# Optimization experiments

Measured on AMD Instinct MI355X. Metric: run time of the kernel, lower is better.

The kernel has to match this reference:

```python
"""Two layers of a hybrid diffusion / flow-matching backbone serving two request groups with the same weights.

Layer 0 (even): RMSNorm + adaLN, then one combined input projection whose columns feed
  mixer A (bidirectional HGRN2 gated linear recurrence, 8 heads, 128x128 state per head and direction) and
  mixer B (chunked gMLP spatial gating, 4 head groups, 128x128 position mixing per group);
  the outputs are concatenated into one output projection; gated residual add.
Layer 1 (odd): RMSNorm + adaLN, then mixer C (FNet-style real 2-D DFT over (positions, channels)
  in 4 channel groups) followed by a linear map; gated residual add.
Every layer: RMSNorm + adaLN, gated ConvFFN (depthwise width-3 centred conv between up-projection
  and SiLU gating); gated residual add. One final RMSNorm.

Group (i), context pass: x_prompt (BATCH, SEQ, D_MODEL) modulated by c_ctx (D_MODEL,); context
  tokens read only context tokens; HGRN2 scans start from zero state.
Group (ii), denoising step: x_sample (DEC_BATCH, DEC_SEQ, D_MODEL) on a grid of width GRID_W,
  modulated by c (DEC_BATCH, D_MODEL); each HGRN2 direction starts from the cached final context
  state of that direction, state_l0_hgrn (DEC_BATCH, 2, A_HEADS, A_DK, A_DV) (axis 1 = forward/backward).

Returns (y_prompt, y_sample, state_l0_hgrn_new):
  y_prompt          (BATCH, SEQ, D_MODEL)
  y_sample          (DEC_BATCH, DEC_SEQ, D_MODEL)
  state_l0_hgrn_new (BATCH, 2, A_HEADS, A_DK, A_DV)  final context scan states of layer 0, [fwd, bwd]
"""
import jax, jax.numpy as jnp
from jax import lax

D_MODEL = 2048
BATCH = 16
SEQ = 256
DEPTH = 2
DEC_BATCH = 8
DEC_SEQ = 1024

GRID_W = 64
A_WIDTH = 1024
A_HEADS = 8
A_DK = A_WIDTH // A_HEADS
A_DV = A_WIDTH // A_HEADS
B_WIDTH = 1024
B_GROUPS = 4
B_CHUNK = 128
C_GROUPS = 4
SCAN_CHUNK = 64
D_FF = 5632
CONV_W = 3
N_HGRN_LAYERS = (DEPTH + 1) // 2
IN_WIDTH_0 = 5 * A_WIDTH + 2 * B_WIDTH
IN_SPLITS = (A_WIDTH, 2 * A_WIDTH, 3 * A_WIDTH, 4 * A_WIDTH, 5 * A_WIDTH, 5 * A_WIDTH + B_WIDTH)
EPS = 1e-6


def _rmsnorm(x, g):
    xf = x.astype(jnp.float32)
    y = xf * lax.rsqrt(jnp.mean(xf * xf, axis=-1, keepdims=True) + EPS)
    return (y * g.astype(jnp.float32)).astype(x.dtype)


def _gla_scan(q, k, v, logf, s0):
    bsz, n, h, _ = q.shape
    dv = v.shape[-1]
    nc = n // SCAN_CHUNK

    def blocks(t):
        return t.reshape(bsz, nc, SCAN_CHUNK, h, t.shape[-1]).transpose(1, 0, 3, 2, 4)

    q, k, v, logf = blocks(q), blocks(k), blocks(v), blocks(logf)
    b = jnp.cumsum(logf, axis=3)
    mid = SCAN_CHUNK // 2
    ref = b[:, :, :, mid - 1:mid, :]
    b_last = b[:, :, :, -1:, :]
    scores = jnp.einsum('nbhik,nbhjk->nbhij', q * jnp.exp(b - ref), k * jnp.exp(ref - b))
    lower = jnp.tril(jnp.ones((SCAN_CHUNK, SCAN_CHUNK), dtype=bool))
    scores = jnp.where(lower, scores, 0.0)
    o_intra = jnp.einsum('nbhij,nbhjv->nbhiv', scores, v)
    q_in = q * jnp.exp(b)
    k_out = k * jnp.exp(b_last - b)
    decay = jnp.exp(b_last[:, :, :, 0, :])

    def step(S, xs):
        qc, kc, vc, dc = xs
        o = jnp.einsum('bhik,bhkv->bhiv', qc, S)
        S = dc[..., None] * S + jnp.einsum('bhjk,bhjv->bhkv', kc, vc)
        return S, o

    s_final, o_inter = lax.scan(step, s0, (q_in, k_out, v, decay))
    o = (o_intra + o_inter).transpose(1, 0, 3, 2, 4).reshape(bsz, n, h, dv)
    return o, s_final


def _mixers_ab(h, w_in, lb_f, lb_b, gnorm, vnorm, ws, bs, w_out, s0):
    bsz, n, _ = h.shape
    f32 = jnp.float32
    proj = h @ w_in
    qa, fzf, fzb, ia, ga, ub, vb = jnp.split(proj, IN_SPLITS, axis=-1)

    def heads(t):
        return t.astype(f32).reshape(bsz, n, A_HEADS, -1)

    q = heads(jax.nn.silu(qa)) * (A_DK ** -0.5)
    v = heads(ia)

    def gates(fz, lb):
        lbh = lb.reshape(A_HEADS, A_DK)
        f = lbh + (1.0 - lbh) * jax.nn.sigmoid(heads(fz))
        return 1.0 - f, jnp.log(f)

    k_f, lf_f = gates(fzf, lb_f)
    k_b, lf_b = gates(fzb, lb_b)
    s0 = s0.astype(f32)
    o_fwd, s_fwd = _gla_scan(q, k_f, v, lf_f, s0[:, 0])
    o_rev, s_bwd = _gla_scan(jnp.flip(q, 1), jnp.flip(k_b, 1), jnp.flip(v, 1), jnp.flip(lf_b, 1), s0[:, 1])
    o_rec = _rmsnorm(o_fwd + jnp.flip(o_rev, 1), gnorm)
    out_a = (o_rec.reshape(bsz, n, A_WIDTH) * jax.nn.silu(ga.astype(f32))).astype(h.dtype)

    u = jax.nn.gelu(ub)
    vv = jax.nn.gelu(vb)
    nck = n // B_CHUNK
    cg = B_WIDTH // B_GROUPS
    vv = _rmsnorm(vv.reshape(bsz, nck, B_CHUNK, B_GROUPS, cg), vnorm.reshape(B_GROUPS, cg))
    mixed = jnp.einsum('gpq,bnqgc->bnpgc', ws, vv) + bs.T[:, :, None]
    out_b = u * mixed.reshape(bsz, n, B_WIDTH)

    out = jnp.concatenate([out_a, out_b], axis=-1) @ w_out
    return out, jnp.stack([s_fwd, s_bwd], axis=1)


def _fourier_mix(h):
    bsz, n, d = h.shape
    hf = h.astype(jnp.float32).reshape(bsz, n, C_GROUPS, d // C_GROUPS)
    return jnp.fft.fftn(hf, axes=(1, 3), norm='ortho').real.reshape(bsz, n, d).astype(h.dtype)


def _conv_ffn(h, w_up, cw, cb, w_down, n_rows):
    bsz, n, _ = h.shape
    up = (h @ w_up).reshape(bsz, n_rows, n // n_rows, 2 * D_FF)
    pad = jnp.pad(up, ((0, 0), (0, 0), (1, 1), (0, 0)))
    conv = pad[:, :, :-2] * cw[0] + pad[:, :, 1:-1] * cw[1] + pad[:, :, 2:] * cw[2] + cb
    gate, val = jnp.split(conv.reshape(bsz, n, 2 * D_FF), 2, axis=-1)
    return (jax.nn.silu(gate) * val) @ w_down


def setup_inputs(seed: int = 0) -> dict:
    key = jax.random.key(seed)
    ks = iter(jax.random.split(key, 48))

    def nrm(shape, scale):
        return scale * jax.random.normal(next(ks), shape, jnp.float32)

    def gain(shape):
        return 1.0 + 0.01 * jax.random.normal(next(ks), shape, jnp.float32)

    d = D_MODEL
    inp = {}
    inp['x_prompt'] = nrm((BATCH, SEQ, d), 1.0)
    inp['x_sample'] = nrm((DEC_BATCH, DEC_SEQ, d), 1.0)
    inp['state_l0_hgrn'] = nrm((DEC_BATCH, 2, A_HEADS, A_DK, A_DV), 0.5)
    inp['c'] = nrm((DEC_BATCH, d), 1.0)
    inp['c_ctx'] = nrm((d,), 1.0)
    inp['mod_w_0'] = nrm((d, 6 * d), 0.5 * d ** -0.5)
    inp['mod_b_0'] = nrm((6 * d,), 0.01)
    inp['norm1_0'] = gain((d,))
    inp['w_in_0'] = nrm((d, IN_WIDTH_0), d ** -0.5)
    inp['hgrn_lb'] = nrm((2, N_HGRN_LAYERS + 1, A_WIDTH), 1.0)
    inp['hgrn_gnorm_0'] = gain((A_DV,))
    inp['gmlp_vnorm_0'] = gain((B_WIDTH,))
    inp['gmlp_ws_0'] = nrm((B_GROUPS, B_CHUNK, B_CHUNK), B_CHUNK ** -0.5)
    inp['gmlp_bs_0'] = nrm((B_GROUPS, B_CHUNK), 0.1)
    inp['w_out_0'] = nrm((A_WIDTH + B_WIDTH, d), (A_WIDTH + B_WIDTH) ** -0.5)
    inp['norm2_0'] = gain((d,))
    inp['ffn_up_0'] = nrm((d, 2 * D_FF), d ** -0.5)
    inp['ffn_conv_w_0'] = nrm((CONV_W, 2 * D_FF), CONV_W ** -0.5)
    inp['ffn_conv_b_0'] = nrm((2 * D_FF,), 0.01)
    inp['ffn_down_0'] = nrm((D_FF, d), D_FF ** -0.5)
    inp['mod_w_1'] = nrm((d, 6 * d), 0.5 * d ** -0.5)
    inp['mod_b_1'] = nrm((6 * d,), 0.01)
    inp['norm1_1'] = gain((d,))
    inp['w_out_1'] = nrm((d, d), d ** -0.5)
    inp['norm2_1'] = gain((d,))
    inp['ffn_up_1'] = nrm((d, 2 * D_FF), d ** -0.5)
    inp['ffn_conv_w_1'] = nrm((CONV_W, 2 * D_FF), CONV_W ** -0.5)
    inp['ffn_conv_b_1'] = nrm((2 * D_FF,), 0.01)
    inp['ffn_down_1'] = nrm((D_FF, d), D_FF ** -0.5)
    inp['final_norm'] = gain((d,))
    return inp


def reference(x_prompt, x_sample, state_l0_hgrn, c, c_ctx,
              mod_w_0, mod_b_0, norm1_0, w_in_0, hgrn_lb, hgrn_gnorm_0, gmlp_vnorm_0, gmlp_ws_0, gmlp_bs_0,
              w_out_0, norm2_0, ffn_up_0, ffn_conv_w_0, ffn_conv_b_0, ffn_down_0,
              mod_w_1, mod_b_1, norm1_1, w_out_1, norm2_1, ffn_up_1, ffn_conv_w_1, ffn_conv_b_1, ffn_down_1,
              final_norm):
    layers = [
        {'mod_w': mod_w_0, 'mod_b': mod_b_0, 'norm1': norm1_0, 'norm2': norm2_0, 'up': ffn_up_0,
         'cw': ffn_conv_w_0, 'cb': ffn_conv_b_0, 'down': ffn_down_0, 'w_in': w_in_0, 'gnorm': hgrn_gnorm_0,
         'vnorm': gmlp_vnorm_0, 'ws': gmlp_ws_0, 'bs': gmlp_bs_0, 'w_out': w_out_0},
        {'mod_w': mod_w_1, 'mod_b': mod_b_1, 'norm1': norm1_1, 'norm2': norm2_1, 'up': ffn_up_1,
         'cw': ffn_conv_w_1, 'cb': ffn_conv_b_1, 'down': ffn_down_1, 'w_out': w_out_1},
    ]
    lb_all = jnp.cumsum(jax.nn.softmax(hgrn_lb.astype(jnp.float32), axis=1), axis=1)

    def run_trunk(x, cond, s0_list, n_rows):
        states = []
        for l in range(DEPTH):
            p = layers[l]
            mod = (jax.nn.silu(cond) @ p['mod_w'] + p['mod_b'])[:, None, :]
            sh1, sc1, g1, sh2, sc2, g2 = jnp.split(mod, 6, axis=-1)
            h = _rmsnorm(x, p['norm1']) * (1.0 + sc1) + sh1
            if l % 2 == 0:
                j = l // 2
                mix, s = _mixers_ab(h, p['w_in'], lb_all[0, j], lb_all[1, j], p['gnorm'], p['vnorm'],
                                    p['ws'], p['bs'], p['w_out'], s0_list[j])
                states.append(s)
            else:
                mix = _fourier_mix(h) @ p['w_out']
            x = x + g1 * mix
            h = _rmsnorm(x, p['norm2']) * (1.0 + sc2) + sh2
            x = x + g2 * _conv_ffn(h, p['up'], p['cw'], p['cb'], p['down'], n_rows)
        return _rmsnorm(x, final_norm), states

    zero_state = jnp.zeros((x_prompt.shape[0], 2, A_HEADS, A_DK, A_DV), jnp.float32)
    y_prompt, ctx_states = run_trunk(x_prompt, c_ctx[None, :], [zero_state] * N_HGRN_LAYERS, 1)
    state_l0_hgrn_new = ctx_states[0].astype(x_prompt.dtype)

    n_rows = x_sample.shape[1] // GRID_W
    y_sample, _ = run_trunk(x_sample, c, [state_l0_hgrn], n_rows)
    return (y_prompt, y_sample, state_l0_hgrn_new)
```

## Files before the change

kernel.hip:

```cpp
#include <hip/hip_runtime.h>
#include <hip/hip_cooperative_groups.h>
#include <cstdio>
#include <cstdint>
namespace cg = cooperative_groups;

#ifndef MK_FUSED
#define MK_FUSED 1
#endif

#define LAS __attribute__((address_space(3)))
typedef unsigned short bf16_t;
typedef short bf16x8 __attribute__((ext_vector_type(8)));
typedef float f32x4 __attribute__((ext_vector_type(4)));
typedef float f32x2 __attribute__((ext_vector_type(2)));
typedef unsigned u32x4 __attribute__((ext_vector_type(4)));
typedef unsigned u32x2 __attribute__((ext_vector_type(2)));

constexpr int D = 2048, T = 12288, TCTX = 4096;
constexpr int DFF = 5632, DFF2 = 11264, INW = 7168, AW = 1024;
constexpr int NPH = 17;
constexpr int NT = 512;

constexpr size_t WS_CTL = 0;
constexpr size_t WS_MOD = 65536;
// ... 31 lines not shown
__device__ __forceinline__ unsigned f2bf(float f) { unsigned u = __builtin_bit_cast(unsigned, f); return (u + 0x7fffu + ((u >> 16) & 1u)) >> 16; }
__device__ __forceinline__ unsigned pk2(float lo, float hi) { unsigned r; asm("v_cvt_pk_bf16_f32 %0, %1, %2" : "=v"(r) : "v"(lo), "v"(hi)); return r; }
__device__ __forceinline__ float bflo(unsigned w) { return __builtin_bit_cast(float, w << 16); }
__device__ __forceinline__ float bfhi(unsigned w) { return __builtin_bit_cast(float, w & 0xffff0000u); }
__device__ __forceinline__ float bf2f(bf16_t b) { return __builtin_bit_cast(float, (unsigned)b << 16); }
__device__ __forceinline__ float wave_sum(float v) {
#pragma unroll
    for (int o = 1; o < 64; o <<= 1) v += __shfl_xor(v, o);
    return v;
}
__device__ __forceinline__ float fast_sigmoid(float x) { return __builtin_amdgcn_rcpf(1.0f + __expf(-x)); }
__device__ __forceinline__ float silu_f(float x) { return x * fast_sigmoid(x); }
__device__ __forceinline__ float gelu_tanh_f(float x) { const float u = 1.5957691216057308f * (x + 0.044715f * x * x * x); return x * fast_sigmoid(u); }
__device__ __forceinline__ int row_bi(int pm) { return pm < 16 ? 0 : 1 + ((pm - 16) >> 2); }
#define LDS_WAIT() asm volatile("s_waitcnt lgkmcnt(0)" ::: "memory")

namespace pg8 {
constexpr int BM = 256, BK = 64, HALF = 128, HTB = HALF * BK * 2, NXCD = 8, WGM = 8;
__device__ __forceinline__ int lds_byte(int r, int c) { const int st = (r >> 4) * 2 + (c >> 5), rr = r & 15, cc = c & 31, ob = rr * 64 + cc * 2; return st * 1024 + (ob ^ (((ob >> 9) & 1) << 5)); }
__device__ __forceinline__ void stage_rc(int b, int& R, int& C) { const int st = b / 1024, sb = b % 1024, swz = sb ^ (((sb >> 9) & 1) << 5); R = (st >> 1) * 16 + swz / 64; C = (st & 1) * 32 + (swz % 64) / 2; }
__device__ __forceinline__ int perm32(int rho) { const int n = rho >> 4, i = rho & 15; return 8 * (i >> 2) + 4 * n + (i & 3); }
__device__ __forceinline__ int permA_conv(int R) { return 8 * (16 * (R >> 6) + (R & 15)) + ((R >> 4) & 3); }

struct Unit { const char* A; const char* B; int e0, e1, e2, e3; };

__device__ __forceinline__ void tile_order(int L, int nM, int nN, int& pm, int& pn) {
    const int nwg = nM * nN; int wgid = L;
    { const int q = nwg / NXCD, r = nwg % NXCD, xcd = wgid % NXCD, off = wgid / NXCD; wgid = (xcd < r ? xcd * (q + 1) : r * (q + 1) + (xcd - r) * q) + off; }
    const int nig = WGM * nN, gid = wgid / nig, fm = gid * WGM, gsz = (nM - fm) < WGM ? (nM - fm) : WGM;
    pm = fm + ((wgid % nig) % gsz); pn = (wgid % nig) / gsz;
}

template <class Epi, class Sched, bool SP2, int PERMA>
__device__ __forceinline__ void gemm_phase(LAS unsigned char* lds, const int lda, const int ldb, const int nt, const size_t hstepA, const size_t hstepB, const Sched& S, const Epi& E) {
    const int tid = threadIdx.x, wid = __builtin_amdgcn_readfirstlane(tid >> 6), lane = tid & 63, wr = wid >> 2, wc = wid & 3, fr = lane & 15, fq = lane >> 4;
    unsigned voffA[2], voffB[2];
#pragma unroll
    for (int i = 0; i < 2; ++i) { int R, C; stage_rc(tid * 16 + i * 8192, R, C); const int Ra = PERMA ? permA_conv(R) : R; const int Rb = (R & ~31) + perm32(R & 31);
        voffA[i] = (unsigned)(Ra * lda + C) * 2u; voffB[i] = (unsigned)(Rb * ldb + C) * 2u; }
    const size_t kstep = (size_t)(BK * 2);
    const unsigned ldsw = (unsigned)wid * 1024u;
    const int aoff = lds_byte(wr * 64 + fr, fq * 8), boff = lds_byte(wc * 32 + fr, fq * 8);
#define PG8_SA(b, h) (((b) * 2 + (h)) * HTB)
#define PG8_SB(b, h) ((4 + (b) * 2 + (h)) * HTB)
#define PG8_STAGE(bufoff, gbase, voff) do { _Pragma("unroll") for (int _i = 0; _i < 2; ++_i) \
        __builtin_amdgcn_global_load_lds((const unsigned*)((const char*)(gbase) + (voff)[_i]), (LAS unsigned*)(lds + (bufoff) + ldsw + _i * 8192), 16, 0, 0); } while (0)
#define PG8_LDA(dst, b, h) do { _Pragma("unroll") for (int m = 0; m < 4; ++m) _Pragma("unroll") for (int k = 0; k < 2; ++k) dst[m][k] = *(const LAS bf16x8*)(lds + PG8_SA(b, h) + aoff + m * 2048 + k * 1024); } while (0)
#define PG8_LDB(dst, b, h) do { _Pragma("unroll") for (int n = 0; n < 2; ++n) _Pragma("unroll") for (int k = 0; k < 2; ++k) dst[n][k] = *(const LAS bf16x8*)(lds + PG8_SB(b, h) + boff + n * 2048 + k * 1024); } while (0)
#define PG8_MMA(ai, bj, At, Bt) do { __builtin_amdgcn_s_setprio(1); _Pragma("unroll") for (int m = 0; m < 4; ++m) _Pragma("unroll") for (int n = 0; n < 2; ++n) _Pragma("unroll") for (int k = 0; k < 2; ++k) \
        acc[ai][bj][m][n] = __builtin_amdgcn_mfma_f32_16x16x32_bf16(Bt[n][k], At[m][k], acc[ai][bj][m][n], 0, 0, 0); __builtin_amdgcn_s_setprio(0); } while (0)
#define PG8_WAIT_V(n) asm volatile("s_waitcnt vmcnt(" #n ")" ::: "memory")
#define PG8_WAIT_L(n) asm volatile("s_waitcnt lgkmcnt(" #n ")" ::: "memory")
#define PG8_BAR __builtin_amdgcn_s_barrier()
#define PG8_SCHED __builtin_amdgcn_sched_barrier(0)
    Unit cur, nxt; int ui = 0;
    if (!S.next(0, cur)) return;
    f32x4 acc[2][2][4][2];
// ... 3 lines not shown
        for (int b = 0; b < 2; ++b)
#pragma unroll
            for (int m = 0; m < 4; ++m)
#pragma unroll
                for (int n = 0; n < 2; ++n) acc[a][b][m][n] = (f32x4){0.f, 0.f, 0.f, 0.f};
    bf16x8 At[4][2], B0[2][2], B1[2][2];
    const char* cA = cur.A; const char* cB = cur.B;
    if constexpr (SP2) {
        PG8_STAGE(PG8_SB(0, 0), cB, voffB); PG8_STAGE(PG8_SB(0, 1), cB + hstepB, voffB); PG8_STAGE(PG8_SA(0, 0), cA, voffA); PG8_STAGE(PG8_SA(0, 1), cA + hstepA, voffA);
        if (wr == 1) PG8_BAR;
        PG8_WAIT_V(2); PG8_BAR;
        PG8_STAGE(PG8_SB(1, 0), cB + kstep, voffB); PG8_STAGE(PG8_SA(1, 0), cA + kstep, voffA); PG8_STAGE(PG8_SB(1, 1), cB + hstepB + kstep, voffB);
        PG8_WAIT_V(6); PG8_BAR;
    } else {
        PG8_STAGE(PG8_SB(0, 0), cB, voffB); PG8_STAGE(PG8_SA(0, 0), cA, voffA); PG8_STAGE(PG8_SB(0, 1), cB + hstepB, voffB); PG8_STAGE(PG8_SA(0, 1), cA + hstepA, voffA);
        if (wr == 1) PG8_BAR;
        PG8_WAIT_V(4); PG8_BAR;
        PG8_STAGE(PG8_SB(1, 0), cB + kstep, voffB); PG8_STAGE(PG8_SA(1, 0), cA + kstep, voffA); PG8_STAGE(PG8_SB(1, 1), cB + hstepB + kstep, voffB);
        PG8_WAIT_V(6); PG8_BAR;
    }
    for (;;) {
        const bool has_next = S.next(ui + 1, nxt);
        const char* nA = has_next ? nxt.A : cA; const char* nB = has_next ? nxt.B : cB;
        for (int t = 0; t < nt; t += 2) {
            const bool last = (t == nt - 2);
            const char* a1 = cA + (size_t)(t + 1) * kstep;
            const char* a2 = last ? nA : cA + (size_t)(t + 2) * kstep; const char* b2 = last ? nB : cB + (size_t)(t + 2) * kstep;
            const char* a3 = a2 + kstep; const char* b3 = b2 + kstep;
            if constexpr (SP2) {
            PG8_LDB(B0, 0, 0); PG8_LDB(B1, 0, 1); PG8_SCHED; PG8_LDA(At, 0, 0); PG8_STAGE(PG8_SA(1, 1), a1 + hstepA, voffA);
            PG8_WAIT_V(8); PG8_WAIT_L(0); PG8_BAR; PG8_MMA(0, 0, At, B0); PG8_MMA(0, 1, At, B1); PG8_BAR; PG8_SCHED;
            PG8_LDA(At, 0, 1); PG8_STAGE(PG8_SB(0, 0), b2, voffB); PG8_STAGE(PG8_SB(0, 1), b2 + hstepB, voffB); PG8_STAGE(PG8_SA(0, 0), a2, voffA);
            PG8_WAIT_V(8); PG8_WAIT_L(0); PG8_BAR; PG8_MMA(1, 0, At, B0); PG8_MMA(1, 1, At, B1); PG8_BAR; PG8_SCHED;
            PG8_LDB(B0, 1, 0); PG8_LDB(B1, 1, 1); PG8_SCHED; PG8_LDA(At, 1, 0); PG8_STAGE(PG8_SA(0, 1), a2 + hstepA, voffA);
            PG8_WAIT_V(8); PG8_WAIT_L(0); PG8_BAR; PG8_MMA(0, 0, At, B0); PG8_MMA(0, 1, At, B1); PG8_BAR; PG8_SCHED;
            PG8_LDA(At, 1, 1); PG8_STAGE(PG8_SB(1, 0), b3, voffB); PG8_STAGE(PG8_SB(1, 1), b3 + hstepB, voffB); PG8_STAGE(PG8_SA(1, 0), a3, voffA);
            PG8_WAIT_V(8); PG8_WAIT_L(0); PG8_BAR; PG8_MMA(1, 0, At, B0); PG8_MMA(1, 1, At, B1); PG8_BAR; PG8_SCHED;
            } else {
            PG8_LDB(B0, 0, 0); PG8_SCHED; PG8_LDA(At, 0, 0); PG8_STAGE(PG8_SA(1, 1), a1 + hstepA, voffA);
            PG8_WAIT_L(8); PG8_BAR; PG8_WAIT_L(0); PG8_MMA(0, 0, At, B0); PG8_BAR; PG8_SCHED;
            PG8_LDB(B1, 0, 1); PG8_STAGE(PG8_SB(0, 0), b2, voffB);
            PG8_BAR; PG8_WAIT_L(0); PG8_MMA(0, 1, At, B1); PG8_BAR;
            PG8_LDA(At, 0, 1); PG8_STAGE(PG8_SA(0, 0), a2, voffA);
            PG8_BAR; PG8_WAIT_L(0); PG8_MMA(1, 0, At, B0); PG8_BAR; PG8_SCHED;
            PG8_STAGE(PG8_SB(0, 1), b2 + hstepB, voffB);
            PG8_WAIT_V(6); PG8_BAR; PG8_MMA(1, 1, At, B1); PG8_BAR;
            PG8_LDB(B0, 1, 0); PG8_SCHED; PG8_LDA(At, 1, 0); PG8_STAGE(PG8_SA(0, 1), a2 + hstepA, voffA);
            PG8_WAIT_L(8); PG8_BAR; PG8_WAIT_L(0); PG8_MMA(0, 0, At, B0); PG8_BAR; PG8_SCHED;
            PG8_LDB(B1, 1, 1); PG8_STAGE(PG8_SB(1, 0), b3, voffB);
            PG8_BAR; PG8_WAIT_L(0); PG8_MMA(0, 1, At, B1); PG8_BAR;
            PG8_LDA(At, 1, 1); PG8_STAGE(PG8_SA(1, 0), a3, voffA);
            PG8_BAR; PG8_WAIT_L(0); PG8_MMA(1, 0, At, B0); PG8_BAR; PG8_SCHED;
            PG8_STAGE(PG8_SB(1, 1), b3 + hstepB, voffB);
            PG8_WAIT_V(6); PG8_BAR; PG8_MMA(1, 1, At, B1); PG8_BAR;
            }
        }
        if (wr == 0) PG8_BAR;
        E(acc, cur, wr, wc, fr, fq);
        if (!has_next) break;
#pragma unroll
        for (int a = 0; a < 2; ++a)
#pragma unroll
            for (int b = 0; b < 2; ++b)
#pragma unroll
                for (int m = 0; m < 4; ++m)
#pragma unroll
                    for (int n = 0; n < 2; ++n) acc[a][b][m][n] = (f32x4){0.f, 0.f, 0.f, 0.f};
        cur = nxt; cA = nA; cB = nB; ++ui;
        if (wr == 1) PG8_BAR;
    }
    PG8_WAIT_V(0);
    PG8_BAR;
#undef PG8_SA
#undef PG8_SB
#undef PG8_STAGE
#undef PG8_LDA
#undef PG8_LDB
#undef PG8_MMA
#undef PG8_WAIT_V
#undef PG8_WAIT_L
#undef PG8_BAR
#undef PG8_SCHED
}
}
using pg8::Unit;
typedef f32x4 Acc[2][2][4][2];

struct SchedDense {
    int nM, nN, G, c; const char* A; const char* B; size_t astep, bstep; int reps;
    __device__ __forceinline__ bool next(int i, Unit& u) const {
        long L = (long)i * G + c; if (L >= (long)reps * nM * nN) return false; L %= (long)nM * nN;
        int pm, pn; pg8::tile_order((int)L, nM, nN, pm, pn);
        u.A = A + (size_t)pm * astep; u.B = B + (size_t)pn * bstep; u.e0 = pm; u.e1 = pn; u.e2 = 0; u.e3 = 0; return true;
    }
};
struct SchedF1 {
    int G, c; const char* A; const char* B;
    __device__ __forceinline__ bool next(int i, Unit& u) const {
        const long L = (long)i * G + c; if (L >= 16 * 48) return false;
        int pmm, pn; pg8::tile_order((int)L, 16, 48, pmm, pn);
        const int g = pmm >> 2, pmd = pmm & 3;
        u.A = A + (size_t)pmd * 256 * 512 * 2; u.B = B + ((size_t)pn * 256 * D + (size_t)g * 512) * 2; u.e0 = pmd; u.e1 = pn; u.e2 = g; u.e3 = 0; return true;
    }
};
struct SchedF2 {
    int G, c, smp; const char* A; const char* B;
    __device__ __forceinline__ bool next(int i, Unit& u) const {
        const long L = (long)i * G + c;
        if (smp) { if (L >= 256) return false; const int l = (int)L, pn2 = l & 1, pm = (l >> 1) & 3, g = (l >> 3) & 3, s = l >> 5;
            u.A = A + (size_t)pm * 256 * 2048 * 2; u.B = B + (((size_t)(g * 512 + pn2 * 256)) * (2 * T) + 2 * (size_t)(TCTX + 1024 * s)) * 2;
            u.e0 = (TCTX + 1024 * s + 256 * pm) >> 8; u.e1 = g * 2 + pn2; u.e2 = 0; u.e3 = 0; return true; }
        if (L >= 128) return false; const int l = (int)L, pn2 = l & 1, g = (l >> 1) & 3, s = l >> 3;
        u.A = A; u.B = B + (((size_t)(g * 512 + pn2 * 256)) * (2 * T) + 2 * (size_t)(256 * s)) * 2;
        u.e0 = s; u.e1 = g * 2 + pn2; u.e2 = 0; u.e3 = 0; return true;
    }
};

struct EpiInProj {
    bf16_t *Q, *V, *GA, *U, *VV; float* LF; const float* lbraw;
    __device__ __forceinline__ void operator()(Acc& acc, const Unit& u, int wr, int wc, int fr, int fq) const {
        const int pm = u.e0, pn = u.e1, seg = pn >> 2;
        const int row0 = pm * 256 + wr * 64 + fr, cs0 = (pn & 3) * 256 + wc * 32 + 8 * fq;
#pragma unroll
        for (int bj = 0; bj < 2; ++bj) {
            const int col = cs0 + bj * 128;
            if (seg == 1 || seg == 2) {
                const float* l0 = lbraw + (seg - 1) * 2048 + col;
                float lb[8];
#pragma unroll
                for (int j = 0; j < 8; ++j) lb[j] = fast_sigmoid(l0[j] - l0[1024 + j]);
#pragma unroll
                for (int ai = 0; ai < 2; ++ai)
#pragma unroll
                    for (int m = 0; m < 4; ++m) {
                        const int row = row0 + ai * 128 + m * 16;
                        f32x4 o0, o1;
#pragma unroll
// ... 13 lines not shown
#pragma unroll
                            for (int e = 0; e < 4; ++e) { v0[e] = silu_f(v0[e]) * 0.08838834764831845f; v1[e] = silu_f(v1[e]) * 0.08838834764831845f; }
                        } else if (seg == 4) {
#pragma unroll
                            for (int e = 0; e < 4; ++e) { v0[e] = silu_f(v0[e]); v1[e] = silu_f(v1[e]); }
                        } else if (seg >= 5) {
#pragma unroll
                            for (int e = 0; e < 4; ++e) { v0[e] = gelu_tanh_f(v0[e]); v1[e] = gelu_tanh_f(v1[e]); }
                        }
                        u32x4 w; w.x = pk2(v0[0], v0[1]); w.y = pk2(v0[2], v0[3]); w.z = pk2(v1[0], v1[1]); w.w = pk2(v1[2], v1[3]);
                        *(u32x4*)(base + (size_t)row * 1024 + col) = w;
                    }
            }
        }
    }
};
struct EpiResid {
    const float* xin0; const float* xin1; float* xout; const float* gate;
    __device__ __forceinline__ void operator()(Acc& acc, const Unit& u, int wr, int wc, int fr, int fq) const {
        const int pm = u.e0, pn = u.e1;
        const int row0 = pm * 256 + wr * 64 + fr, col0 = pn * 256 + wc * 32 + 8 * fq;
        const float* g = gate + (size_t)row_bi(pm) * 12288 + col0;
        const float* xin = pm < 16 ? xin0 : xin1 - (size_t)TCTX * D;
#pragma unroll
        for (int bj = 0; bj < 2; ++bj) {
            const f32x4 g0 = *(const f32x4*)(g + bj * 128), g1 = *(const f32x4*)(g + bj * 128 + 4);
#pragma unroll
            for (int ai = 0; ai < 2; ++ai)
#pragma unroll
                for (int m = 0; m < 4; ++m) {
                    const size_t off = (size_t)(row0 + ai * 128 + m * 16) * D + col0 + bj * 128;
                    const f32x4 x0 = *(const f32x4*)(xin + off), x1 = *(const f32x4*)(xin + off + 4);
                    *(f32x4*)(xout + off) = x0 + g0 * acc[ai][bj][m][0]; *(f32x4*)(xout + off + 4) = x1 + g1 * acc[ai][bj][m][1];
                }
        }
    }
};
__device__ __forceinline__ float dpp_shr1(float src, float old) { return __builtin_bit_cast(float, __builtin_amdgcn_update_dpp(__builtin_bit_cast(int, old), __builtin_bit_cast(int, src), 0x111, 0xf, 0xf, false)); }
__device__ __forceinline__ float dpp_shl1(float src, float old) { return __builtin_bit_cast(float, __builtin_amdgcn_update_dpp(__builtin_bit_cast(int, old), __builtin_bit_cast(int, src), 0x101, 0xf, 0xf, false)); }
struct EpiConv {
    bf16_t* ACT; const float* cw; const float* cb; LAS float* xch;
    __device__ __forceinline__ void operator()(Acc& acc, const Unit& u, int wr, int wc, int fr, int fq) const {
        const int pm = u.e0, pn = u.e1; const bool ctx = pm < 16;
        LAS float* mine = xch + (wr * 4 + wc) * 64; const LAS float* other = xch + ((wr ^ 1) * 4 + wc) * 64;
        if (wr == 0) { if (fr == 15) {
#pragma unroll
            for (int bj = 0; bj < 2; ++bj)
#pragma unroll
                for (int n = 0; n < 2; ++n) *(LAS f32x4*)(mine + ((bj * 2 + n) * 4 + fq) * 4) = acc[1][bj][3][n]; } }
        else { if (fr == 0) {
#pragma unroll
            for (int bj = 0; bj < 2; ++bj)
#pragma unroll
                for (int n = 0; n < 2; ++n) *(LAS f32x4*)(mine + ((bj * 2 + n) * 4 + fq) * 4) = acc[0][bj][0][n]; } }
        LDS_WAIT(); __builtin_amdgcn_s_barrier(); asm volatile("" ::: "memory");
        const bool zl = !ctx && fr == 8, zr = !ctx && fr == 7;
        const int wcol0 = 128 * pn + 32 * wc + 8 * fq;
// ... 124 lines not shown
        it += NGW; const bool h2 = it < i1 && cvt_pick(a, set, it, cur);
        if (h2) cvt_load(cur, lane, r0);
        cvt_store(nxt, lane, r1, scr);
        if (!h2) break;
    }
}
__device__ __forceinline__ void dft_tables(unsigned char* ws, int gt, int GT) {
    bf16_t* DC = (bf16_t*)(ws + WS_DFTC); bf16_t* D256 = (bf16_t*)(ws + WS_DFT256); bf16_t* D1024 = (bf16_t*)(ws + WS_DFT1024);
    for (int i = gt; i < 1024 * 512; i += GT) { const int r = i >> 9, k = i & 511, c = r & 511; const float ang = 2.0f * (float)((c * k) & 511) * (1.0f / 512.0f);
        const float v = (r < 512 ? cospif(ang) : sinpif(ang)) * 0.04419417382415922f; DC[i] = (bf16_t)f2bf(v); }
    for (int i = gt; i < 256 * 512; i += GT) { const int p = i >> 9, k = i & 511, n = k & 255; const float ang = 2.0f * (float)((p * n) & 255) * (1.0f / 256.0f);
        const float v = (k < 256 ? cospif(ang) : -sinpif(ang)) * 0.0625f; D256[i] = (bf16_t)f2bf(v); }
    for (int i = gt; i < 1024 * 2048; i += GT) { const int p = i >> 11, k = i & 2047, n = k & 1023; const float ang = 2.0f * (float)((p * n) & 1023) * (1.0f / 1024.0f);
        const float v = (k < 1024 ? cospif(ang) : -sinpif(ang)) * 0.03125f; D1024[i] = (bf16_t)f2bf(v); }
}
__device__ __forceinline__ void phase_prologue(KA a, LAS unsigned char* lds, int vcu, int G) {
    const int tid = threadIdx.x, lane = tid & 63, wave = __builtin_amdgcn_readfirstlane(tid >> 6);
    unsigned char* ws = a->ws;
    __syncthreads();
    if (vcu < 192) {
        const int l = vcu / 96, n0 = (vcu % 96) * 128;
        const float* Wm = a->in[l ? 20 : 5]; const float* bm = a->in[l ? 21 : 6];
        LAS float* S = (LAS float*)lds;
        for (int i = tid; i < 2048 * 9; i += NT) { const int k = i / 9, bi = i % 9; const float cv = bi == 0 ? a->in[4][k] : a->in[3][(bi - 1) * 2048 + k]; S[k * 12 + bi] = silu_f(cv); }
        __syncthreads();
        const int l4 = tid & 31, rg = tid >> 5;
        f32x4 accm[9];
#pragma unroll
        for (int bi = 0; bi < 9; ++bi) accm[bi] = (f32x4){0.f, 0.f, 0.f, 0.f};
#pragma unroll 8
        for (int kk = 0; kk < 128; ++kk) {
            const int k = rg + 16 * kk;
            const f32x4 w = *(const f32x4*)(Wm + (size_t)k * 12288 + n0 + 4 * l4);
            const f32x4 s0 = *(const LAS f32x4*)(S + k * 12), s1 = *(const LAS f32x4*)(S + k * 12 + 4); const float s8 = S[k * 12 + 8];
            accm[0] += s0[0] * w; accm[1] += s0[1] * w; accm[2] += s0[2] * w; accm[3] += s0[3] * w;
            accm[4] += s1[0] * w; accm[5] += s1[1] * w; accm[6] += s1[2] * w; accm[7] += s1[3] * w; accm[8] += s8 * w;
        }
        __syncthreads();
        LAS float* red = (LAS float*)lds;
#pragma unroll
        for (int bi = 0; bi < 9; ++bi) *(LAS f32x4*)(red + (rg * 9 + bi) * 128 + 4 * l4) = accm[bi];
        __syncthreads();
        float* MOD = (float*)(ws + WS_MOD) + (size_t)l * 9 * 12288;
        for (int o = tid; o < 9 * 128; o += NT) { const int bi = o >> 7, n = o & 127; float s = bm[n0 + n];
#pragma unroll
            for (int r = 0; r < 16; ++r) s += red[(r * 9 + bi) * 128 + n];
            MOD[(size_t)bi * 12288 + n0 + n] = s; }
// ... 346 lines not shown
#define CAT ((bf16_t*)(ws + WS_CAT))
#define ACT ((bf16_t*)(ws + WS_ACT))
#define PQT ((bf16_t*)(ws + WS_PQT))
#ifndef PHMASK
#define PHMASK 0x1FFFF
#endif
#define IN(k) (((PHMASK >> (k)) & 1) && lo <= (k) && (k) < hi)
#ifndef REPMASK
#define REPMASK 0
#endif
#ifndef REPN
#define REPN 2
#endif
#define REPS(k) for (int rep_ = 0; rep_ < (((REPMASK >> (k)) & 1) ? REPN : 1); ++rep_)
#define SEAM(k) do { if (IN(k) && IN((k) + 1)) { XcdBarrier b_; b_.bar = (unsigned*)(ws + WS_CTL); b_.x = xb_xcc_id(); b_.st = (volatile LAS unsigned*)(lds + LDS_MISC); xcd_barrier(b_); } a = kargs(); } while (0)

    if (IN(0)) REPS(0) phase_prologue(a, lds, vcu, G);
    SEAM(0);
    if (IN(1)) REPS(1) phase_norm_mod(a->in[0], a->in[1], a->in[7], MOD0, MOD0 + D, Hb, vcu, G);
    SEAM(1);
    if (IN(2)) {
        const int GG = G == 256 ? 224 : G;
        if (bx < GG) {
            SchedDense S{48, INW / 256, GG, bx, (const char*)Hb, (const char*)(ws + WS_WIN), (size_t)256 * D * 2, (size_t)256 * D * 2, ((REPMASK >> 2) & 1) ? REPN : 1};
            EpiInProj E{(bf16_t*)(ws + WS_Q), (bf16_t*)(ws + WS_V), (bf16_t*)(ws + WS_GA), (bf16_t*)(ws + WS_U), (bf16_t*)(ws + WS_VV), (float*)(ws + WS_LF), a->in[9]};
            pg8::gemm_phase<EpiInProj, SchedDense, PG8_SP2, 0>(lds, D, D, D / 64, (size_t)128 * D * 2, (size_t)128 * D * 2, S, E);
        } else {
            const int hw = (bx - GG) * 8 + __builtin_amdgcn_readfirstlane(threadIdx.x >> 6);
            convert_set(a, lds, 1, hw, (G - GG) * 8);
            convert_set(a, lds, 2, hw, (G - GG) * 8, 0, 4096);
            dft_tables(ws, (bx - GG) * NT + threadIdx.x, (G - GG) * NT);
        }
    }
    SEAM(2);
    if (IN(3)) REPS(3) phase_mixers(a, lds, vcu, G);
    SEAM(3);
    if (IN(4)) REPS(4) phase_finalize_a(a, vcu, G);
    SEAM(4);
    if (IN(5)) {
        SchedDense S{48, 8, G, bx, (const char*)CAT, (const char*)(ws + WS_WOUT0), (size_t)256 * D * 2, (size_t)256 * D * 2, ((REPMASK >> 5) & 1) ? REPN : 1};
        EpiResid E{a->in[0], a->in[1], X, MOD0 + 2 * D};
        pg8::gemm_phase<EpiResid, SchedDense, PG8_SP2, 0>(lds, D, D, D / 64, (size_t)128 * D * 2, (size_t)128 * D * 2, S, E);
    }
    SEAM(5);
    if (IN(6)) REPS(6) phase_norm_mod(X, X + (size_t)TCTX * D, a->in[15], MOD0 + 3 * D, MOD0 + 4 * D, Hb, vcu, G);
    SEAM(6);
    if (IN(7)) {
        const int GG = G == 256 ? 240 : G;
        if (bx < GG) {
            SchedDense S{48, DFF / 128, GG, bx, (const char*)Hb, (const char*)(ws + WS_WUP0), (size_t)256 * D * 2, (size_t)256 * D * 2, ((REPMASK >> 7) & 1) ? REPN : 1};
            EpiConv E{ACT, a->in[17], a->in[18], (LAS float*)(lds + LDS_XCH)};
            pg8::gemm_phase<EpiConv, SchedDense, PG8_SP2, 1>(lds, D, D, D / 64, (size_t)4 * D * 2, (size_t)128 * D * 2, S, E);
        } else convert_set(a, lds, 2, (bx - GG) * 8 + __builtin_amdgcn_readfirstlane(threadIdx.x >> 6), (G - GG) * 8, 4096);
    }
    SEAM(7);
    if (IN(8)) {
        SchedDense S{48, 8, G, bx, (const char*)ACT, (const char*)(ws + WS_WDN0), (size_t)256 * DFF * 2, (size_t)256 * DFF * 2, ((REPMASK >> 8) & 1) ? REPN : 1};
        EpiResid E{X, X + (size_t)TCTX * D, X, MOD0 + 5 * D};
        pg8::gemm_phase<EpiResid, SchedDense, PG8_SP2, 0>(lds, DFF, DFF, DFF / 64, (size_t)128 * DFF * 2, (size_t)128 * DFF * 2, S, E);
    }
    SEAM(8);
    if (IN(9)) REPS(9) phase_norm_mod(X, X + (size_t)TCTX * D, a->in[22], MOD1, MOD1 + D, Hb, vcu, G);
    SEAM(9);
    if (IN(10)) REPS(10) {
        SchedF1 S{G, bx, (const char*)(ws + WS_DFTC), (const char*)Hb};
        EpiF1 E{PQT};
        pg8::gemm_phase<EpiF1, SchedF1, PG8_SP2, 0>(lds, 512, D, 8, (size_t)128 * 512 * 2, (size_t)128 * D * 2, S, E);
    }
    SEAM(10);
    if (IN(11)) REPS(11) {
        { SchedF2 S{G, bx, 1, (const char*)(ws + WS_DFT1024), (const char*)PQT}; EpiBf16 E{CAT, D};
          pg8::gemm_phase<EpiBf16, SchedF2, PG8_SP2, 0>(lds, 2048, 2 * T, 32, (size_t)128 * 2048 * 2, (size_t)128 * 2 * T * 2, S, E); }
        { SchedF2 S{G, bx, 0, (const char*)(ws + WS_DFT256), (const char*)PQT}; EpiBf16 E{CAT, D};
          pg8::gemm_phase<EpiBf16, SchedF2, PG8_SP2, 0>(lds, 512, 2 * T, 8, (size_t)128 * 512 * 2, (size_t)128 * 2 * T * 2, S, E); }
    }
    SEAM(11);
    if (IN(12)) {
        SchedDense S{48, 8, G, bx, (const char*)CAT, (const char*)(ws + WS_WOUT1), (size_t)256 * D * 2, (size_t)256 * D * 2, ((REPMASK >> 12) & 1) ? REPN : 1};
        EpiResid E{X, X + (size_t)TCTX * D, X, MOD1 + 2 * D};
        pg8::gemm_phase<EpiResid, SchedDense, PG8_SP2, 0>(lds, D, D, D / 64, (size_t)128 * D * 2, (size_t)128 * D * 2, S, E);
    }
    SEAM(12);
    if (IN(13)) REPS(13) phase_norm_mod(X, X + (size_t)TCTX * D, a->in[24], MOD1 + 3 * D, MOD1 + 4 * D, Hb, vcu, G);
    SEAM(13);
    if (IN(14)) {
        SchedDense S{48, DFF / 128, G, bx, (const char*)Hb, (const char*)(ws + WS_WUP1), (size_t)256 * D * 2, (size_t)256 * D * 2, ((REPMASK >> 14) & 1) ? REPN : 1};
        EpiConv E{ACT, a->in[26], a->in[27], (LAS float*)(lds + LDS_XCH)};
        pg8::gemm_phase<EpiConv, SchedDense, PG8_SP2, 1>(lds, D, D, D / 64, (size_t)4 * D * 2, (size_t)128 * D * 2, S, E);
    }
    SEAM(14);
    if (IN(15)) {
        SchedDense S{48, 8, G, bx, (const char*)ACT, (const char*)(ws + WS_WDN1), (size_t)256 * DFF * 2, (size_t)256 * DFF * 2, ((REPMASK >> 15) & 1) ? REPN : 1};
        EpiResid E{X, X + (size_t)TCTX * D, X, MOD1 + 5 * D};
        pg8::gemm_phase<EpiResid, SchedDense, PG8_SP2, 0>(lds, DFF, DFF, DFF / 64, (size_t)128 * DFF * 2, (size_t)128 * DFF * 2, S, E);
    }
    SEAM(15);
    if (IN(16)) REPS(16) phase_final_norm(X, a->in[29], vcu, G);
#undef IN
#undef SEAM
#undef ws
#undef X
#undef MOD0
#undef MOD1
#undef Hb
#undef CAT
#undef ACT
#undef PQT
}

extern "C" void kernel_launch(void* const* d_in, const int* in_sizes, int n_in, void* d_out, int out_size, void* d_ws, size_t ws_size, hipStream_t stream) {
    static int grid = 0;
    if (grid == 0) {
        if (n_in != 30 || ws_size < WS_END) { fprintf(stderr, "kernel_launch: need 30 inputs and %zu bytes of workspace (got %d, %zu)\n", (size_t)WS_END, n_in, ws_size); grid = -1; return; }
        int dev = 0, cus = 0, per_cu = 0;
        if (hipGetDevice(&dev) != hipSuccess || hipDeviceGetAttribute(&cus, hipDeviceAttributeMultiprocessorCount, dev) != hipSuccess) { grid = -1; return; }
        if (hipFuncSetAttribute((const void*)mk_fwd, hipFuncAttributeMaxDynamicSharedMemorySize, LDS_BYTES) != hipSuccess) { fprintf(stderr, "kernel_launch: hipFuncSetAttribute failed\n"); grid = -1; return; }
        if (hipOccupancyMaxActiveBlocksPerMultiprocessor(&per_cu, (const void*)mk_fwd, NT, LDS_BYTES) != hipSuccess || per_cu < 1) { fprintf(stderr, "kernel_launch: occupancy query says %d blocks per CU\n", per_cu); grid = -1; return; }
// ... 22 lines not shown
```

Before: 2.674 ms.

## Split-K the tail wave of N=2048 GEMMs to balance 384 tiles over 256 CTAs

The four output GEMMs with N=2048 (48x8 = 384 tiles) previously ran 1.5 waves on 256 workgroups. A new scheduler gives every workgroup one full tile, then splits the remaining 128 tiles in two along K. The two halves write fp32 partials to a workspace slab, and an atomic counter picks the second finisher to reduce them and run the residual epilogue. The residual epilogue is also restructured to batch its loads before its stores, and the modulation setup loop is unrolled. This adds slab traffic and an atomic handshake in exchange for removing the half-empty tail wave.

```diff
diff --git a/kernel.hip b/kernel.hip
--- a/kernel.hip
+++ b/kernel.hip
@@ -77,7 +77,7 @@
 __device__ __forceinline__ int perm32(int rho) { const int n = rho >> 4, i = rho & 15; return 8 * (i >> 2) + 4 * n + (i & 3); }
 __device__ __forceinline__ int permA_conv(int R) { return 8 * (16 * (R >> 6) + (R & 15)) + ((R >> 4) & 3); }
 
-struct Unit { const char* A; const char* B; int e0, e1, e2, e3; };
+struct Unit { const char* A; const char* B; int e0, e1, e2, nt, sp; };
 
 __device__ __forceinline__ void tile_order(int L, int nM, int nN, int& pm, int& pn) {
     const int nwg = nM * nN; int wgid = L;
@@ -86,8 +86,8 @@
     pm = fm + ((wgid % nig) % gsz); pn = (wgid % nig) / gsz;
 }
 
-template <class Epi, class Sched, bool SP2, int PERMA>
-__device__ __forceinline__ void gemm_phase(LAS unsigned char* lds, const int lda, const int ldb, const int nt, const size_t hstepA, const size_t hstepB, const Sched& S, const Epi& E) {
+template <class Epi, class Sched, bool SP2, int PERMA, bool SPLIT = false>
+__device__ __forceinline__ void gemm_phase(LAS unsigned char* lds, const int lda, const int ldb, const size_t hstepA, const size_t hstepB, const Sched& S, const Epi& E, float* slabs = nullptr, unsigned* scnt = nullptr) {
     const int tid = threadIdx.x, wid = __builtin_amdgcn_readfirstlane(tid >> 6), lane = tid & 63, wr = wid >> 2, wc = wid & 3, fr = lane & 15, fq = lane >> 4;
     unsigned voffA[2], voffB[2];
 #pragma unroll
@@ -137,6 +137,7 @@
     for (;;) {
         const bool has_next = S.next(ui + 1, nxt);
         const char* nA = has_next ? nxt.A : cA; const char* nB = has_next ? nxt.B : cB;
+        const int nt = SPLIT ? cur.nt : S.nt;
         for (int t = 0; t < nt; t += 2) {
             const bool last = (t == nt - 2);
             const char* a1 = cA + (size_t)(t + 1) * kstep;
@@ -171,7 +172,43 @@
             }
         }
         if (wr == 0) PG8_BAR;
-        E(acc, cur, wr, wc, fr, fq);
+        bool do_epi = true;
+        if constexpr (SPLIT) if (cur.sp) {
+            const int pair = (cur.sp - 1) >> 1, kpart = (cur.sp - 1) & 1;
+            {
+                const __amdgpu_buffer_rsrc_t rs = __builtin_amdgcn_make_buffer_rsrc((void*)slabs, (short)0, 256 * 32 * 512 * 16, 0x00020000);
+                const unsigned v0 = (unsigned)(((pair * 2 + kpart) * 32 * 512 + tid) * 16);
+#pragma unroll
+                for (int r = 0; r < 32; ++r) __builtin_amdgcn_raw_buffer_store_b128(__builtin_bit_cast(u32x4, acc[r >> 4][(r >> 3) & 1][(r >> 1) & 3][r & 1]), rs, v0 + (unsigned)r * 8192u, 0, 16);
+            }
+            asm volatile("s_waitcnt vmcnt(0)" ::: "memory");
+            PG8_BAR;
+            LAS unsigned* flag = (LAS unsigned*)(lds + 131072 + 8192 + 64);
+            if (tid == 0) {
+                const unsigned old = __hip_atomic_fetch_add(scnt + pair, 1u, __ATOMIC_RELAXED, __HIP_MEMORY_SCOPE_AGENT);
+                if (old == 1u) { __builtin_amdgcn_fence(__ATOMIC_ACQUIRE, "agent"); asm volatile("s_waitcnt vmcnt(0)" ::: "memory"); }
+                *flag = old;
+            }
+            asm volatile("s_waitcnt lgkmcnt(0)" ::: "memory");
+            PG8_BAR;
+            asm volatile("" ::: "memory");
+            do_epi = (*(volatile LAS unsigned*)flag == 1u);
+            if (do_epi) {
+                const float* s0 = slabs + ((size_t)(pair * 2) * 32 * 512 + tid) * 4; const float* s1 = s0 + (size_t)32 * 512 * 4;
+#pragma unroll
+                for (int r = 0; r < 32; ++r) acc[r >> 4][(r >> 3) & 1][(r >> 1) & 3][r & 1] = *(const f32x4*)(s0 + (size_t)r * 2048);
+#pragma unroll
+                for (int rb = 0; rb < 32; rb += 16) {
+                    f32x4 t[16];
+#pragma unroll
+                    for (int r = 0; r < 16; ++r) t[r] = *(const f32x4*)(s1 + (size_t)(rb + r) * 2048);
+                    asm volatile("" ::: "memory");
+#pragma unroll
+                    for (int r = 0; r < 16; ++r) acc[(rb + r) >> 4][((rb + r) >> 3) & 1][((rb + r) >> 1) & 3][(rb + r) & 1] += t[r];
+                }
+            }
+        }
+        if (do_epi) E(acc, cur, wr, wc, fr, fq);
         if (!has_next) break;
 #pragma unroll
         for (int a = 0; a < 2; ++a)
@@ -202,32 +239,43 @@
 typedef f32x4 Acc[2][2][4][2];
 
 struct SchedDense {
-    int nM, nN, G, c; const char* A; const char* B; size_t astep, bstep; int reps;
+    int nM, nN, G, c; const char* A; const char* B; size_t astep, bstep; int reps, nt;
     __device__ __forceinline__ bool next(int i, Unit& u) const {
         long L = (long)i * G + c; if (L >= (long)reps * nM * nN) return false; L %= (long)nM * nN;
         int pm, pn; pg8::tile_order((int)L, nM, nN, pm, pn);
-        u.A = A + (size_t)pm * astep; u.B = B + (size_t)pn * bstep; u.e0 = pm; u.e1 = pn; u.e2 = 0; u.e3 = 0; return true;
+        u.A = A + (size_t)pm * astep; u.B = B + (size_t)pn * bstep; u.e0 = pm; u.e1 = pn; u.e2 = 0; u.nt = nt; u.sp = 0; return true;
+    }
+};
+struct SchedSplit2 {
+    int G, c; const char* A; const char* B; size_t astep, bstep; int nt;
+    __device__ __forceinline__ bool next(int i, Unit& u) const {
+        int L = c, kpart = 0, sp = 0, n = nt; size_t koff = 0;
+        if (G != 256) { L = i * G + c; if (L >= 384) return false; }
+        else if (i > 1) return false;
+        else if (i == 1) { const int x = c & 7, t = c >> 3, j = t >> 1; kpart = t & 1; L = 256 + 8 * j + x; sp = 1 + 2 * (8 * j + x) + kpart; n = nt / 2; koff = (size_t)kpart * n * 128; }
+        int pm, pn; pg8::tile_order(L, 48, 8, pm, pn);
+        u.A = A + (size_t)pm * astep + koff; u.B = B + (size_t)pn * bstep + koff; u.e0 = pm; u.e1 = pn; u.e2 = 0; u.nt = n; u.sp = sp; return true;
     }
 };
 struct SchedF1 {
-    int G, c; const char* A; const char* B;
+    int G, c; const char* A; const char* B; int nt;
     __device__ __forceinline__ bool next(int i, Unit& u) const {
         const long L = (long)i * G + c; if (L >= 16 * 48) return false;
         int pmm, pn; pg8::tile_order((int)L, 16, 48, pmm, pn);
         const int g = pmm >> 2, pmd = pmm & 3;
-        u.A = A + (size_t)pmd * 256 * 512 * 2; u.B = B + ((size_t)pn * 256 * D + (size_t)g * 512) * 2; u.e0 = pmd; u.e1 = pn; u.e2 = g; u.e3 = 0; return true;
+        u.A = A + (size_t)pmd * 256 * 512 * 2; u.B = B + ((size_t)pn * 256 * D + (size_t)g * 512) * 2; u.e0 = pmd; u.e1 = pn; u.e2 = g; u.nt = 8; u.sp = 0; return true;
     }
 };
 struct SchedF2 {
-    int G, c, smp; const char* A; const char* B;
+    int G, c, smp; const char* A; const char* B; int nt;
     __device__ __forceinline__ bool next(int i, Unit& u) const {
         const long L = (long)i * G + c;
         if (smp) { if (L >= 256) return false; const int l = (int)L, pn2 = l & 1, pm = (l >> 1) & 3, g = (l >> 3) & 3, s = l >> 5;
             u.A = A + (size_t)pm * 256 * 2048 * 2; u.B = B + (((size_t)(g * 512 + pn2 * 256)) * (2 * T) + 2 * (size_t)(TCTX + 1024 * s)) * 2;
-            u.e0 = (TCTX + 1024 * s + 256 * pm) >> 8; u.e1 = g * 2 + pn2; u.e2 = 0; u.e3 = 0; return true; }
+            u.e0 = (TCTX + 1024 * s + 256 * pm) >> 8; u.e1 = g * 2 + pn2; u.e2 = 0; u.nt = 32; u.sp = 0; return true; }
         if (L >= 128) return false; const int l = (int)L, pn2 = l & 1, g = (l >> 1) & 3, s = l >> 3;
         u.A = A; u.B = B + (((size_t)(g * 512 + pn2 * 256)) * (2 * T) + 2 * (size_t)(256 * s)) * 2;
-        u.e0 = s; u.e1 = g * 2 + pn2; u.e2 = 0; u.e3 = 0; return true;
+        u.e0 = s; u.e1 = g * 2 + pn2; u.e2 = 0; u.nt = 8; u.sp = 0; return true;
     }
 };
 
@@ -287,17 +335,23 @@
         const int row0 = pm * 256 + wr * 64 + fr, col0 = pn * 256 + wc * 32 + 8 * fq;
         const float* g = gate + (size_t)row_bi(pm) * 12288 + col0;
         const float* xin = pm < 16 ? xin0 : xin1 - (size_t)TCTX * D;
-#pragma unroll
-        for (int bj = 0; bj < 2; ++bj) {
-            const f32x4 g0 = *(const f32x4*)(g + bj * 128), g1 = *(const f32x4*)(g + bj * 128 + 4);
-#pragma unroll
-            for (int ai = 0; ai < 2; ++ai)
-#pragma unroll
-                for (int m = 0; m < 4; ++m) {
-                    const size_t off = (size_t)(row0 + ai * 128 + m * 16) * D + col0 + bj * 128;
-                    const f32x4 x0 = *(const f32x4*)(xin + off), x1 = *(const f32x4*)(xin + off + 4);
-                    *(f32x4*)(xout + off) = x0 + g0 * acc[ai][bj][m][0]; *(f32x4*)(xout + off + 4) = x1 + g1 * acc[ai][bj][m][1];
-                }
+        f32x4 gv[2][2];
+#pragma unroll
+        for (int bj = 0; bj < 2; ++bj) { gv[bj][0] = *(const f32x4*)(g + bj * 128); gv[bj][1] = *(const f32x4*)(g + bj * 128 + 4); }
+#pragma unroll
+        for (int ai = 0; ai < 2; ++ai) {
+            f32x4 xv[4][2][2];
+#pragma unroll
+            for (int m = 0; m < 4; ++m)
+#pragma unroll
+                for (int bj = 0; bj < 2; ++bj) { const float* p = xin + (size_t)(row0 + ai * 128 + m * 16) * D + col0 + bj * 128; xv[m][bj][0] = *(const f32x4*)p; xv[m][bj][1] = *(const f32x4*)(p + 4); }
+            asm volatile("" ::: "memory");
+#pragma unroll
+            for (int m = 0; m < 4; ++m)
+#pragma unroll
+                for (int bj = 0; bj < 2; ++bj) { float* p = xout + (size_t)(row0 + ai * 128 + m * 16) * D + col0 + bj * 128;
+                    *(f32x4*)p = xv[m][bj][0] + gv[bj][0] * acc[ai][bj][m][0]; *(f32x4*)(p + 4) = xv[m][bj][1] + gv[bj][1] * acc[ai][bj][m][1]; }
+            asm volatile("" ::: "memory");
         }
     }
 };
@@ -468,7 +522,18 @@
         const int l = vcu / 96, n0 = (vcu % 96) * 128;
         const float* Wm = a->in[l ? 20 : 5]; const float* bm = a->in[l ? 21 : 6];
         LAS float* S = (LAS float*)lds;
-        for (int i = tid; i < 2048 * 9; i += NT) { const int k = i / 9, bi = i % 9; const float cv = bi == 0 ? a->in[4][k] : a->in[3][(bi - 1) * 2048 + k]; S[k * 12 + bi] = silu_f(cv); }
+        {
+            const float* cc = a->in[4]; const float* cs = a->in[3];
+            float cv[4][9];
+#pragma unroll
+            for (int j = 0; j < 4; ++j) { const int k = tid + NT * j; cv[j][0] = cc[k];
+#pragma unroll
+                for (int bi = 1; bi < 9; ++bi) cv[j][bi] = cs[(bi - 1) * 2048 + k]; }
+#pragma unroll
+            for (int j = 0; j < 4; ++j) { const int k = tid + NT * j;
+#pragma unroll
+                for (int bi = 0; bi < 9; ++bi) S[k * 12 + bi] = silu_f(cv[j][bi]); }
+        }
         __syncthreads();
         const int l4 = tid & 31, rg = tid >> 5;
         f32x4 accm[9];
@@ -861,9 +926,9 @@
     if (IN(2)) {
         const int GG = G == 256 ? 224 : G;
         if (bx < GG) {
-            SchedDense S{48, INW / 256, GG, bx, (const char*)Hb, (const char*)(ws + WS_WIN), (size_t)256 * D * 2, (size_t)256 * D * 2, ((REPMASK >> 2) & 1) ? REPN : 1};
+            SchedDense S{48, INW / 256, GG, bx, (const char*)Hb, (const char*)(ws + WS_WIN), (size_t)256 * D * 2, (size_t)256 * D * 2, ((REPMASK >> 2) & 1) ? REPN : 1, D / 64};
             EpiInProj E{(bf16_t*)(ws + WS_Q), (bf16_t*)(ws + WS_V), (bf16_t*)(ws + WS_GA), (bf16_t*)(ws + WS_U), (bf16_t*)(ws + WS_VV), (float*)(ws + WS_LF), a->in[9]};
-            pg8::gemm_phase<EpiInProj, SchedDense, PG8_SP2, 0>(lds, D, D, D / 64, (size_t)128 * D * 2, (size_t)128 * D * 2, S, E);
+            pg8::gemm_phase<EpiInProj, SchedDense, PG8_SP2, 0>(lds, D, D, (size_t)128 * D * 2, (size_t)128 * D * 2, S, E);
         } else {
             const int hw = (bx - GG) * 8 + __builtin_amdgcn_readfirstlane(threadIdx.x >> 6);
             convert_set(a, lds, 1, hw, (G - GG) * 8);
@@ -877,9 +942,9 @@
     if (IN(4)) REPS(4) phase_finalize_a(a, vcu, G);
     SEAM(4);
     if (IN(5)) {
-        SchedDense S{48, 8, G, bx, (const char*)CAT, (const char*)(ws + WS_WOUT0), (size_t)256 * D * 2, (size_t)256 * D * 2, ((REPMASK >> 5) & 1) ? REPN : 1};
+        SchedSplit2 S{G, bx, (const char*)CAT, (const char*)(ws + WS_WOUT0), (size_t)256 * D * 2, (size_t)256 * D * 2, D / 64};
         EpiResid E{a->in[0], a->in[1], X, MOD0 + 2 * D};
-        pg8::gemm_phase<EpiResid, SchedDense, PG8_SP2, 0>(lds, D, D, D / 64, (size_t)128 * D * 2, (size_t)128 * D * 2, S, E);
+        pg8::gemm_phase<EpiResid, SchedSplit2, PG8_SP2, 0, true>(lds, D, D, (size_t)128 * D * 2, (size_t)128 * D * 2, S, E, (float*)(ws + WS_OF), (unsigned*)(ws + WS_CTL) + 4096 + 0 * 128);
     }
     SEAM(5);
     if (IN(6)) REPS(6) phase_norm_mod(X, X + (size_t)TCTX * D, a->in[15], MOD0 + 3 * D, MOD0 + 4 * D, Hb, vcu, G);
@@ -887,51 +952,59 @@
     if (IN(7)) {
         const int GG = G == 256 ? 240 : G;
         if (bx < GG) {
-            SchedDense S{48, DFF / 128, GG, bx, (const char*)Hb, (const char*)(ws + WS_WUP0), (size_t)256 * D * 2, (size_t)256 * D * 2, ((REPMASK >> 7) & 1) ? REPN : 1};
+            SchedDense S{48, DFF / 128, GG, bx, (const char*)Hb, (const char*)(ws + WS_WUP0), (size_t)256 * D * 2, (size_t)256 * D * 2, ((REPMASK >> 7) & 1) ? REPN : 1, D / 64};
             EpiConv E{ACT, a->in[17], a->in[18], (LAS float*)(lds + LDS_XCH)};
-            pg8::gemm_phase<EpiConv, SchedDense, PG8_SP2, 1>(lds, D, D, D / 64, (size_t)4 * D * 2, (size_t)128 * D * 2, S, E);
+            pg8::gemm_phase<EpiConv, SchedDense, PG8_SP2, 1>(lds, D, D, (size_t)4 * D * 2, (size_t)128 * D * 2, S, E);
         } else convert_set(a, lds, 2, (bx - GG) * 8 + __builtin_amdgcn_readfirstlane(threadIdx.x >> 6), (G - GG) * 8, 4096);
     }
     SEAM(7);
     if (IN(8)) {
-        SchedDense S{48, 8, G, bx, (const char*)ACT, (const char*)(ws + WS_WDN0), (size_t)256 * DFF * 2, (size_t)256 * DFF * 2, ((REPMASK >> 8) & 1) ? REPN : 1};
+#ifdef PROBE_G4
+        {
+            SchedSplit2 S{G, bx, (const char*)ACT, (const char*)(ws + WS_WDN0), (size_t)256 * DFF * 2, (size_t)256 * DFF * 2, DFF / 64};
+            EpiResid E{X, X + (size_t)TCTX * D, (float*)(ws + WS_V), MOD0 + 5 * D};
+            pg8::gemm_phase<EpiResid, SchedSplit2, PG8_SP2, 0, true>(lds, DFF, DFF, (size_t)128 * DFF * 2, (size_t)128 * DFF * 2, S, E, (float*)(ws + WS_OF), (unsigned*)(ws + WS_CTL) + 4096 + 5 * 128);
+            __syncthreads();
+        }
+#endif
+        SchedSplit2 S{G, bx, (const char*)ACT, (const char*)(ws + WS_WDN0), (size_t)256 * DFF * 2, (size_t)256 * DFF * 2, DFF / 64};
         EpiResid E{X, X + (size_t)TCTX * D, X, MOD0 + 5 * D};
-        pg8::gemm_phase<EpiResid, SchedDense, PG8_SP2, 0>(lds, DFF, DFF, DFF / 64, (size_t)128 * DFF * 2, (size_t)128 * DFF * 2, S, E);
+        pg8::gemm_phase<EpiResid, SchedSplit2, PG8_SP2, 0, true>(lds, DFF, DFF, (size_t)128 * DFF * 2, (size_t)128 * DFF * 2, S, E, (float*)(ws + WS_OF), (unsigned*)(ws + WS_CTL) + 4096 + 1 * 128);
     }
     SEAM(8);
     if (IN(9)) REPS(9) phase_norm_mod(X, X + (size_t)TCTX * D, a->in[22], MOD1, MOD1 + D, Hb, vcu, G);
     SEAM(9);
     if (IN(10)) REPS(10) {
-        SchedF1 S{G, bx, (const char*)(ws + WS_DFTC), (const char*)Hb};
+        SchedF1 S{G, bx, (const char*)(ws + WS_DFTC), (const char*)Hb, 8};
         EpiF1 E{PQT};
-        pg8::gemm_phase<EpiF1, SchedF1, PG8_SP2, 0>(lds, 512, D, 8, (size_t)128 * 512 * 2, (size_t)128 * D * 2, S, E);
+        pg8::gemm_phase<EpiF1, SchedF1, PG8_SP2, 0>(lds, 512, D, (size_t)128 * 512 * 2, (size_t)128 * D * 2, S, E);
     }
     SEAM(10);
     if (IN(11)) REPS(11) {
-        { SchedF2 S{G, bx, 1, (const char*)(ws + WS_DFT1024), (const char*)PQT}; EpiBf16 E{CAT, D};
-          pg8::gemm_phase<EpiBf16, SchedF2, PG8_SP2, 0>(lds, 2048, 2 * T, 32, (size_t)128 * 2048 * 2, (size_t)128 * 2 * T * 2, S, E); }
-        { SchedF2 S{G, bx, 0, (const char*)(ws + WS_DFT256), (const char*)PQT}; EpiBf16 E{CAT, D};
-          pg8::gemm_phase<EpiBf16, SchedF2, PG8_SP2, 0>(lds, 512, 2 * T, 8, (size_t)128 * 512 * 2, (size_t)128 * 2 * T * 2, S, E); }
+        { SchedF2 S{G, bx, 1, (const char*)(ws + WS_DFT1024), (const char*)PQT, 32}; EpiBf16 E{CAT, D};
+          pg8::gemm_phase<EpiBf16, SchedF2, PG8_SP2, 0>(lds, 2048, 2 * T, (size_t)128 * 2048 * 2, (size_t)128 * 2 * T * 2, S, E); }
+        { SchedF2 S{G, bx, 0, (const char*)(ws + WS_DFT256), (const char*)PQT, 8}; EpiBf16 E{CAT, D};
+          pg8::gemm_phase<EpiBf16, SchedF2, PG8_SP2, 0>(lds, 512, 2 * T, (size_t)128 * 512 * 2, (size_t)128 * 2 * T * 2, S, E); }
     }
     SEAM(11);
     if (IN(12)) {
-        SchedDense S{48, 8, G, bx, (const char*)CAT, (const char*)(ws + WS_WOUT1), (size_t)256 * D * 2, (size_t)256 * D * 2, ((REPMASK >> 12) & 1) ? REPN : 1};
+        SchedSplit2 S{G, bx, (const char*)CAT, (const char*)(ws + WS_WOUT1), (size_t)256 * D * 2, (size_t)256 * D * 2, D / 64};
         EpiResid E{X, X + (size_t)TCTX * D, X, MOD1 + 2 * D};
-        pg8::gemm_phase<EpiResid, SchedDense, PG8_SP2, 0>(lds, D, D, D / 64, (size_t)128 * D * 2, (size_t)128 * D * 2, S, E);
+        pg8::gemm_phase<EpiResid, SchedSplit2, PG8_SP2, 0, true>(lds, D, D, (size_t)128 * D * 2, (size_t)128 * D * 2, S, E, (float*)(ws + WS_OF), (unsigned*)(ws + WS_CTL) + 4096 + 2 * 128);
     }
     SEAM(12);
     if (IN(13)) REPS(13) phase_norm_mod(X, X + (size_t)TCTX * D, a->in[24], MOD1 + 3 * D, MOD1 + 4 * D, Hb, vcu, G);
     SEAM(13);
     if (IN(14)) {
-        SchedDense S{48, DFF / 128, G, bx, (const char*)Hb, (const char*)(ws + WS_WUP1), (size_t)256 * D * 2, (size_t)256 * D * 2, ((REPMASK >> 14) & 1) ? REPN : 1};
+        SchedDense S{48, DFF / 128, G, bx, (const char*)Hb, (const char*)(ws + WS_WUP1), (size_t)256 * D * 2, (size_t)256 * D * 2, ((REPMASK >> 14) & 1) ? REPN : 1, D / 64};
         EpiConv E{ACT, a->in[26], a->in[27], (LAS float*)(lds + LDS_XCH)};
-        pg8::gemm_phase<EpiConv, SchedDense, PG8_SP2, 1>(lds, D, D, D / 64, (size_t)4 * D * 2, (size_t)128 * D * 2, S, E);
+        pg8::gemm_phase<EpiConv, SchedDense, PG8_SP2, 1>(lds, D, D, (size_t)4 * D * 2, (size_t)128 * D * 2, S, E);
     }
     SEAM(14);
     if (IN(15)) {
-        SchedDense S{48, 8, G, bx, (const char*)ACT, (const char*)(ws + WS_WDN1), (size_t)256 * DFF * 2, (size_t)256 * DFF * 2, ((REPMASK >> 15) & 1) ? REPN : 1};
+        SchedSplit2 S{G, bx, (const char*)ACT, (const char*)(ws + WS_WDN1), (size_t)256 * DFF * 2, (size_t)256 * DFF * 2, DFF / 64};
         EpiResid E{X, X + (size_t)TCTX * D, X, MOD1 + 5 * D};
-        pg8::gemm_phase<EpiResid, SchedDense, PG8_SP2, 0>(lds, DFF, DFF, DFF / 64, (size_t)128 * DFF * 2, (size_t)128 * DFF * 2, S, E);
+        pg8::gemm_phase<EpiResid, SchedSplit2, PG8_SP2, 0, true>(lds, DFF, DFF, (size_t)128 * DFF * 2, (size_t)128 * DFF * 2, S, E, (float*)(ws + WS_OF), (unsigned*)(ws + WS_CTL) + 4096 + 3 * 128);
     }
     SEAM(15);
     if (IN(16)) REPS(16) phase_final_norm(X, a->in[29], vcu, G);
```

Result: no change. 2.658 ms (-0.6%).
